# Optimization experiments

Measured on AMD Instinct MI355X. Metric: run time of the kernel, lower is better.

Reference implementation:

```python
import math
import jax, jax.numpy as jnp
from jax import lax

D_MODEL = 1024
BATCH = 16
SEQ = 256
DEPTH = 2
DEC_BATCH = 2
DEC_SEQ = 4096
PAST_LEN = 256

GRID_W = 64
HY_CH = D_MODEL // 2
FILT_BANDS = 16
FILT_EMB = 1 + 2 * FILT_BANDS
FILT_ORDER = 64
FAST_DECAY_PCT = 0.3
SLOW_DECAY_PCT = 1.5
DECAY_TARGET = 1e-2
MAX_DECAY = math.log(DECAY_TARGET) / FAST_DECAY_PCT
MIN_DECAY = math.log(DECAY_TARGET) / SLOW_DECAY_PCT
SHORT_CONV = 3
MLA_HEADS = 4
QK_NOPE = 128
QK_ROPE = 64
V_HEAD = 128
Q_LORA = D_MODEL // 4
KV_LORA = D_MODEL // 8
ROPE_THETA = 10000.0
Q_BLOCK = 128
FN_GROUPS = 8
FN_GROUP_CH = D_MODEL // FN_GROUPS
D_FF = 4 * D_MODEL
ALPHA = (2 * DEPTH) ** 0.25
BETA = (8 * DEPTH) ** -0.25
LN_EPS = 1e-5
RMS_EPS = 1e-6
W_IN0 = 3 * HY_CH + Q_LORA + KV_LORA + QK_ROPE
MIX_OUT0 = HY_CH + MLA_HEADS * V_HEAD


def layer_norm_plain(x):
    xf = x.astype(jnp.float32)
    mu = jnp.mean(xf, axis=-1, keepdims=True)
    var = jnp.mean(jnp.square(xf - mu), axis=-1, keepdims=True)
    return (xf - mu) * lax.rsqrt(var + LN_EPS)


def layer_norm(x, g, b):
    y = layer_norm_plain(x) * g.astype(jnp.float32) + b.astype(jnp.float32)
    return y.astype(x.dtype)


def rms_norm(x, g):
    xf = x.astype(jnp.float32)
    y = xf * lax.rsqrt(jnp.mean(jnp.square(xf), axis=-1, keepdims=True) + RMS_EPS)
    return (y * g.astype(jnp.float32)).astype(x.dtype)


def modulation(cond, w, b):
    m = jax.nn.silu(cond) @ w + b
    return jnp.split(m[:, None, :], 6, axis=-1)


def adaln(x, shift, scale):
    return (layer_norm_plain(x) * (1.0 + scale.astype(jnp.float32)) + shift.astype(jnp.float32)).astype(x.dtype)


def post_residual(x, out, gate, g, b):
    return layer_norm(ALPHA * x + gate * out, g, b)


def short_conv3(x, w, b):
    xp = jnp.pad(x, ((0, 0), (1, 1), (0, 0)))
    return xp[:, :-2] * w[0] + xp[:, 1:-1] * w[1] + xp[:, 2:] * w[2] + b


def hyena_filters(L, w1, b1, freq, w2, b2, w3):
    f32 = jnp.float32
    t = jnp.linspace(0.0, 1.0, L, dtype=f32)[:, None]
    w_ang = 2.0 * math.pi * jnp.arange(L, dtype=f32) / L
    bands = jnp.linspace(1e-4, FILT_BANDS - 1, FILT_BANDS, dtype=f32)
    ang = w_ang[:, None] * bands[None, :]
    z = jnp.concatenate([t, jnp.cos(ang), -jnp.sin(ang)], axis=-1)
    fr = freq.astype(f32)
    h = jnp.sin(fr * (z @ w1.astype(f32) + b1.astype(f32)))
    h = jnp.sin(fr * (h @ w2.astype(f32) + b2.astype(f32)))
    h = h @ w3.astype(f32)
    deltas = jnp.abs(jnp.linspace(MIN_DECAY, MAX_DECAY, HY_CH, dtype=f32))
    decay = jnp.exp(-t * deltas[None, :])
    h = h.reshape(L, 2, HY_CH) * decay[:, None, :]
    h = h / jnp.sum(jnp.abs(h), axis=(0, 1), keepdims=True)
    return h[:, 0], h[:, 1]


def long_conv_bidir(u, h_fwd, h_bwd, skip):
    L = u.shape[1]
    uf = u.astype(jnp.float32)
    k = jnp.concatenate([h_fwd, jnp.zeros((1, HY_CH), jnp.float32), h_bwd[1:][::-1]], axis=0)
    U = jnp.fft.rfft(uf, n=2 * L, axis=1)
    K = jnp.fft.rfft(k, n=2 * L, axis=0)
    y = jnp.fft.irfft(U * K[None], n=2 * L, axis=1)[:, :L]
    return y + uf * skip.astype(jnp.float32)


def hyena_mixer(p, conv_w, conv_b, hf_w1, hf_b1, hf_freq, hf_w2, hf_b2, hf_w3, hf_skip):
    L = p.shape[1]
    p = short_conv3(p, conv_w, conv_b)
    x0, x1, v = jnp.split(p, 3, axis=-1)
    h_fwd, h_bwd = hyena_filters(L, hf_w1, hf_b1, hf_freq, hf_w2, hf_b2, hf_w3)
    v = long_conv_bidir(v * x1, h_fwd, h_bwd, hf_skip).astype(p.dtype)
    return v * x0


def grid_rope_tables(L):
    rows = L // GRID_W
    f32 = jnp.float32
    row = jnp.repeat(jnp.arange(rows, dtype=f32), GRID_W)
    col = jnp.tile(jnp.arange(GRID_W, dtype=f32), rows)
    half = QK_ROPE // 2
    inv = 1.0 / (ROPE_THETA ** (jnp.arange(0, half, 2, dtype=f32) / half))
    ar = row[:, None] * inv[None, :]
    ac = col[:, None] * inv[None, :]
    ang = jnp.stack([ar, ar, ac, ac], axis=1).reshape(L, QK_ROPE)
    return jnp.cos(ang), jnp.sin(ang)


def apply_rope(x, cos, sin):
    xs = x.reshape(x.shape[:-1] + (2, 2, QK_ROPE // 4))
    x1, x2 = xs[..., 0, :], xs[..., 1, :]
    rot = jnp.stack([-x2, x1], axis=-2).reshape(x.shape)
    return (x * cos + rot * sin).astype(x.dtype)


def block_attention(q, k, v):
    b, lq, h, dk = q.shape
    nb = lq // Q_BLOCK
    scale = 1.0 / math.sqrt(dk)
    qb = q.reshape(b, nb, Q_BLOCK, h, dk).transpose(1, 0, 2, 3, 4)

    def attend(q_blk):
        s = jnp.einsum('bqhd,bkhd->bhqk', q_blk, k).astype(jnp.float32) * scale
        p = jax.nn.softmax(s, axis=-1)
        return jnp.einsum('bhqk,bkhd->bqhd', p.astype(v.dtype), v)

    ob = lax.map(attend, qb)
    return ob.transpose(1, 0, 2, 3, 4).reshape(b, lq, h, v.shape[-1])


def mla_query(q_c, q_norm, q_up):
    b, l, _ = q_c.shape
    q = (rms_norm(q_c, q_norm) @ q_up).reshape(b, l, MLA_HEADS, QK_NOPE + QK_ROPE)
    return q[..., :QK_NOPE], q[..., QK_NOPE:]


def mla_attend(q_nope, q_pe, kv_n, k_pe, kv_up):
    b, lk, _ = kv_n.shape
    kv = (kv_n @ kv_up).reshape(b, lk, MLA_HEADS, QK_NOPE + V_HEAD)
    k_nope, v = kv[..., :QK_NOPE], kv[..., QK_NOPE:]
    k_rope = jnp.broadcast_to(k_pe[:, :, None, :], (b, lk, MLA_HEADS, QK_ROPE)).astype(k_nope.dtype)
    k = jnp.concatenate([k_nope, k_rope], axis=-1)
    q = jnp.concatenate([q_nope, q_pe.astype(q_nope.dtype)], axis=-1)
    o = block_attention(q, k, v)
    return o.reshape(o.shape[0], o.shape[1], MLA_HEADS * V_HEAD)


def ab_front(x, mods, w_in, hyena_p):
    h = adaln(x, mods[0], mods[1])
    z = h @ w_in
    hy, q_c, kv_c, k_pe = jnp.split(z, [3 * HY_CH, 3 * HY_CH + Q_LORA, 3 * HY_CH + Q_LORA + KV_LORA], axis=-1)
    y_hy = hyena_mixer(hy, *hyena_p)
    return y_hy, q_c, kv_c, k_pe


def layer_ab_context(x, mods, w_in, hyena_p, mla_p, w_out, g, b):
    q_norm, q_up, kv_norm, kv_up = mla_p
    y_hy, q_c, kv_c, k_pe = ab_front(x, mods, w_in, hyena_p)
    q_nope, q_pe = mla_query(q_c, q_norm, q_up)
    kv_n = rms_norm(kv_c, kv_norm)
    y_mla = mla_attend(q_nope, q_pe, kv_n, k_pe, kv_up)
    out = jnp.concatenate([y_hy, y_mla.astype(y_hy.dtype)], axis=-1) @ w_out
    return post_residual(x, out, mods[2], g, b), kv_n, k_pe


def layer_ab_latent(x, mods, ctx_ckv, ctx_krope, w_in, hyena_p, mla_p, w_out, g, b):
    q_norm, q_up, kv_norm, kv_up = mla_p
    L = x.shape[1]
    y_hy, q_c, kv_c, k_pe = ab_front(x, mods, w_in, hyena_p)
    cos, sin = grid_rope_tables(L)
    q_nope, q_pe = mla_query(q_c, q_norm, q_up)
    q_pe = apply_rope(q_pe, cos[None, :, None, :], sin[None, :, None, :])
    k_pe = apply_rope(k_pe, cos[None], sin[None])
    kv_n = rms_norm(kv_c, kv_norm)
    kv_all = jnp.concatenate([kv_n, ctx_ckv.astype(kv_n.dtype)], axis=1)
    kpe_all = jnp.concatenate([k_pe, ctx_krope.astype(k_pe.dtype)], axis=1)
    y_mla = mla_attend(q_nope, q_pe, kv_all, kpe_all, kv_up)
    out = jnp.concatenate([y_hy, y_mla.astype(y_hy.dtype)], axis=-1) @ w_out
    return post_residual(x, out, mods[2], g, b)


def fourier_mix(h):
    b, l, d = h.shape
    hg = h.astype(jnp.float32).reshape(b, l, FN_GROUPS, FN_GROUP_CH)
    y = jnp.fft.fft2(hg, axes=(1, 3), norm='ortho').real
    return y.reshape(b, l, d).astype(h.dtype)


def layer_c(x, mods, w_out, g, b):
    h = adaln(x, mods[0], mods[1])
    out = fourier_mix(h) @ w_out
    return post_residual(x, out, mods[2], g, b)


def channel_mixer(x, mods, w1, w2, g, b):
    h = adaln(x, mods[3], mods[4])
    out = jnp.square(jax.nn.relu(h @ w1)) @ w2
    return post_residual(x, out, mods[5], g, b)


def setup_inputs(seed: int = 0) -> dict:
    key = jax.random.key(seed)
    ks = iter(jax.random.split(key, 48))
    f32 = jnp.float32

    def nrm(shape, scale):
        return jax.random.normal(next(ks), shape, f32) * scale

    def gain(n):
        return 1.0 + nrm((n,), 0.02)

    d = D_MODEL
    inp = {}
    inp['x_prompt'] = nrm((BATCH, SEQ, d), 1.0)
    inp['x_sample'] = nrm((DEC_BATCH, DEC_SEQ, d), 1.0)
    inp['cache_l0_ckv'] = nrm((DEC_BATCH, PAST_LEN, KV_LORA), 1.0)
    inp['cache_l0_krope'] = nrm((DEC_BATCH, PAST_LEN, QK_ROPE), 1.0)
    inp['c'] = nrm((DEC_BATCH, d), 1.0)
    inp['c_ctx'] = nrm((d,), 1.0)
    inp['l0_ada_w'] = nrm((d, 6 * d), d ** -0.5)
    inp['l0_ada_b'] = nrm((6 * d,), 0.02)
    inp['l0_w_in'] = nrm((d, W_IN0), d ** -0.5)
    inp['l0_conv_w'] = nrm((SHORT_CONV, 3 * HY_CH), SHORT_CONV ** -0.5)
    inp['l0_conv_b'] = nrm((3 * HY_CH,), 0.02)
    inp['l0_hf_w1'] = nrm((FILT_EMB, FILT_ORDER), FILT_EMB ** -0.5)
    inp['l0_hf_b1'] = nrm((FILT_ORDER,), 0.1)
    inp['l0_hf_freq'] = 1.0 + nrm((FILT_ORDER,), 0.1)
    inp['l0_hf_w2'] = nrm((FILT_ORDER, FILT_ORDER), FILT_ORDER ** -0.5)
    inp['l0_hf_b2'] = nrm((FILT_ORDER,), 0.1)
    inp['l0_hf_w3'] = nrm((FILT_ORDER, 2 * HY_CH), FILT_ORDER ** -0.5)
    inp['l0_hf_skip'] = nrm((HY_CH,), 0.5)
    inp['l0_q_norm'] = gain(Q_LORA)
    inp['l0_q_up'] = nrm((Q_LORA, MLA_HEADS * (QK_NOPE + QK_ROPE)), Q_LORA ** -0.5)
    inp['l0_kv_norm'] = gain(KV_LORA)
    inp['l0_kv_up'] = nrm((KV_LORA, MLA_HEADS * (QK_NOPE + V_HEAD)), KV_LORA ** -0.5)
    inp['l0_w_out'] = nrm((MIX_OUT0, d), BETA * MIX_OUT0 ** -0.5)
    inp['l0_ln1_g'] = gain(d)
    inp['l0_ln1_b'] = nrm((d,), 0.02)
    inp['l0_mlp_w1'] = nrm((d, D_FF), d ** -0.5)
    inp['l0_mlp_w2'] = nrm((D_FF, d), BETA * D_FF ** -0.5)
    inp['l0_ln2_g'] = gain(d)
    inp['l0_ln2_b'] = nrm((d,), 0.02)
    inp['l1_ada_w'] = nrm((d, 6 * d), d ** -0.5)
    inp['l1_ada_b'] = nrm((6 * d,), 0.02)
    inp['l1_w_out'] = nrm((d, d), BETA * d ** -0.5)
    inp['l1_ln1_g'] = gain(d)
    inp['l1_ln1_b'] = nrm((d,), 0.02)
    inp['l1_mlp_w1'] = nrm((d, D_FF), d ** -0.5)
    inp['l1_mlp_w2'] = nrm((D_FF, d), BETA * D_FF ** -0.5)
    inp['l1_ln2_g'] = gain(d)
    inp['l1_ln2_b'] = nrm((d,), 0.02)
    return inp


# ... rest of the reference not shown
```

## Files before the change

kernel.hip:

```cpp
#include <hip/hip_runtime.h>
#include <hip/hip_bf16.h>
#include <cstdio>
#include <cstdint>
#include <cmath>
namespace pg8 {
#define PG8_LAS __attribute__((address_space(3)))
typedef unsigned short bf16_t;
typedef short bf16x8 __attribute__((ext_vector_type(8)));
typedef float f32x4 __attribute__((ext_vector_type(4)));
typedef unsigned u32x4 __attribute__((ext_vector_type(4)));
constexpr int BM = 256, BK = 64, HALF = 128, HTB = HALF * BK * 2  , STAGE_BYTES = 8 * HTB, NXCD = 8, WGM = 8;

__host__ __device__ __forceinline__ int lds_byte(int r, int c) { const int st = (r >> 4) * 2 + (c >> 5), rr = r & 15, cc = c & 31, ob = rr * 64 + cc * 2; return st * 1024 + (ob ^ (((ob >> 9) & 1) << 5)); }
__host__ __device__ __forceinline__ void stage_rc(int b, int& R, int& C) { const int st = b / 1024, sb = b % 1024, swz = sb ^ (((sb >> 9) & 1) << 5); R = (st >> 1) * 16 + swz / 64; C = (st & 1) * 32 + (swz % 64) / 2; }
__host__ __device__ __forceinline__ int perm32(int rho) { const int n = rho >> 4, i = rho & 15; return 8 * (i >> 2) + 4 * n + (i & 3); }

struct Unit { int pm, pn; int k0, nt, mode, slab, need, tile; };
struct Gemm { const bf16_t* A; const bf16_t* Bt; int M, N, K; };

struct StaticOrder {
    int nM, nN, nwg, G, c;
    __host__ __device__ void init(int M, int N, int G_, int c_) { nM = M / BM; nN = N / BM; nwg = nM * nN; G = G_; c = c_; }
    __host__ __device__ bool next(int i, Unit& u) const {
        const long L = (long)i * G + c; if (L >= nwg) return false;
        int wgid = (int)L; { const int q = nwg / NXCD, r = nwg % NXCD, xcd = wgid % NXCD, off = wgid / NXCD; wgid = (xcd < r ? xcd * (q + 1) : r * (q + 1) + (xcd - r) * q) + off; }
        const int nig = WGM * nN, gid = wgid / nig, fm = gid * WGM, gsz = (nM - fm) < WGM ? (nM - fm) : WGM;
        u.pm = fm + ((wgid % nig) % gsz); u.pn = (wgid % nig) / gsz; u.k0 = 0; u.nt = 0; u.mode = 0; u.slab = 0; u.need = 0; u.tile = 0; return true;
    }
    static constexpr bool SPLIT = false;
    __device__ __forceinline__ void a_ready(const Unit&) const {}
    __device__ __forceinline__ void done(const Unit&) const {}
};

struct SplitOrder {
    static constexpr bool SPLIT = true;
    int nM, nN, NT, per, c, lo, hi, tf, ns, give_last, P; float* slabs; unsigned* cnt;
    __device__ __forceinline__ void init(int M, int N, int K, int G_, int c_, float* slabs_, unsigned* cnt_) {
        nM = M / BM; nN = N / BM; NT = K / BK; c = c_; slabs = slabs_; cnt = cnt_;
        const int TU = nM * nN * NT; per = (TU + G_ - 1) / G_; per += per & 1;
        lo = c * per; hi = lo + per < TU ? lo + per : TU; if (lo >= TU) { lo = 0; hi = 0; }
        tf = lo / NT; ns = hi > lo ? (hi - 1) / NT - tf + 1 : 0; give_last = (hi % NT) != 0 ? 1 : 0;
        int a = per, b = NT; while (b) { const int t = a % b; a = b; b = t; } P = NT / a;
    }
    __device__ __forceinline__ int giver_index(int j) const { return j - j / P; }
    __device__ __forceinline__ bool next(int i, Unit& u) const {
        if (i >= ns) return false;
        int sidx; if (ns == 1) sidx = 0; else if (give_last && i == 0) sidx = ns - 1; else if (i == ns - 1) sidx = 0; else sidx = i - give_last + 1;
        const int T = tf + sidx, tlo = T * NT, thi = tlo + NT; const int a = lo > tlo ? lo : tlo, b = hi < thi ? hi : thi;
        const int nig = WGM * nN, gid = T / nig, fm = gid * WGM, gsz = (nM - fm) < WGM ? (nM - fm) : WGM;
        u.pm = fm + ((T % nig) % gsz); u.pn = (T % nig) / gsz; u.k0 = a - tlo; u.nt = b - a; u.tile = T;
        if (b != thi) { u.mode = 1; u.slab = giver_index(c); u.need = 0; }
        else if (a != tlo) { const int c0 = tlo / per; u.mode = 2; u.slab = giver_index(c0); u.need = c - c0; }
        else { u.mode = 0; u.slab = 0; u.need = 0; }
        return true;
    }
    __device__ __forceinline__ void a_ready(const Unit&) const {}
    __device__ __forceinline__ void done(const Unit&) const {}
};
__device__ __forceinline__ unsigned cvt_pk_bf16(float lo, float hi) { unsigned r; asm volatile("v_cvt_pk_bf16_f32 %0, %1, %2" : "=v"(r) : "v"(lo), "v"(hi)); return r; }
template <class Epi, class Sched, bool ALIGN_EPI = false, bool SP2 = false, int MF = 4>
__device__ __forceinline__ void gemm_phase(PG8_LAS unsigned char* lds, const Gemm g, const Sched& S, const Epi& E, const int tid) {
    const int wid = __builtin_amdgcn_readfirstlane(tid >> 6), lane = tid & 63, wr = wid >> 2, wc = wid & 3, fr = lane & 15, fq = lane >> 4;
    const int K = g.K, nt = K / BK;
    unsigned voffA[2], voffB[2];
#pragma unroll
    for (int i = 0; i < 2; ++i) { int R, C; stage_rc(tid * 16 + i * 8192, R, C); const int Rb = Epi::PERM ? ((R & ~31) + perm32(R & 31)) : R;
        voffA[i] = (unsigned)(R * K + C) * 2u; voffB[i] = (unsigned)(Rb * K + C) * 2u; }
    const size_t kstep = (size_t)(BK * 2);
    const size_t hstepB = (size_t)HALF * K * 2, tstepB = 2 * hstepB;
    const size_t hstepA = (size_t)(32 * MF) * K * 2, tstepA = 2 * hstepA;
    const unsigned ldsw = (unsigned)wid * 1024u;
    const int aoff = lds_byte(wr * (16 * MF) + fr, fq * 8), boff = lds_byte(wc * 32 + fr, fq * 8);
#define PG8_SA(b, h) (((b) * 2 + (h)) * HTB)
#define PG8_SB(b, h) ((4 + (b) * 2 + (h)) * HTB)
#define PG8_STAGE(bufoff, gbase, voff) do { _Pragma("unroll") for (int _i = 0; _i < 2; ++_i) \
        __builtin_amdgcn_global_load_lds((const unsigned*)((const char*)(gbase) + (voff)[_i]), (PG8_LAS unsigned*)(lds + (bufoff) + ldsw + _i * 8192), 16, 0, 0); } while (0)
#define PG8_LDA(dst, b, h) do { _Pragma("unroll") for (int m = 0; m < MF; ++m) _Pragma("unroll") for (int k = 0; k < 2; ++k) dst[m][k] = *(const PG8_LAS bf16x8*)(lds + PG8_SA(b, h) + aoff + m * 2048 + k * 1024); } while (0)
#define PG8_LDB(dst, b, h) do { _Pragma("unroll") for (int n = 0; n < 2; ++n) _Pragma("unroll") for (int k = 0; k < 2; ++k) dst[n][k] = *(const PG8_LAS bf16x8*)(lds + PG8_SB(b, h) + boff + n * 2048 + k * 1024); } while (0)
#define PG8_MMA(ai, bj, At, Bt) do { __builtin_amdgcn_s_setprio(1); _Pragma("unroll") for (int m = 0; m < MF; ++m) _Pragma("unroll") for (int n = 0; n < 2; ++n) _Pragma("unroll") for (int k = 0; k < 2; ++k) \
        acc[ai][bj][m][n] = __builtin_amdgcn_mfma_f32_16x16x32_bf16(Bt[n][k], At[m][k], acc[ai][bj][m][n], 0, 0, 0); __builtin_amdgcn_s_setprio(0); } while (0)
#define PG8_WAIT_V(n) asm volatile("s_waitcnt vmcnt(" #n ")" ::: "memory")
#define PG8_WAIT_L(n) asm volatile("s_waitcnt lgkmcnt(" #n ")" ::: "memory")
#define PG8_BAR __builtin_amdgcn_s_barrier()
#define PG8_SCHED __builtin_amdgcn_sched_barrier(0)
    Unit cur, nxt; int ui = 0;
    if (!S.next(0, cur)) return;
    f32x4 acc[2][2][4][2];
#pragma unroll
    for (int a = 0; a < 2; ++a)
#pragma unroll
        for (int b = 0; b < 2; ++b)
#pragma unroll
            for (int m = 0; m < 4; ++m)
#pragma unroll
                for (int n = 0; n < 2; ++n) acc[a][b][m][n] = (f32x4){0.f, 0.f, 0.f, 0.f};
    bf16x8 At[4][2], B0[2][2], B1[2][2];
    const char* cA = (const char*)g.A + (size_t)cur.pm * tstepA + (size_t)cur.k0 * kstep; const char* cB = (const char*)g.Bt + (size_t)cur.pn * tstepB + (size_t)cur.k0 * kstep;
    S.a_ready(cur);
    if constexpr (SP2) {
        PG8_STAGE(PG8_SB(0, 0), cB, voffB); PG8_STAGE(PG8_SB(0, 1), cB + hstepB, voffB); PG8_STAGE(PG8_SA(0, 0), cA, voffA); PG8_STAGE(PG8_SA(0, 1), cA + hstepA, voffA);
        if (wr == 1) PG8_BAR;
        PG8_WAIT_V(2); PG8_BAR;
        PG8_STAGE(PG8_SB(1, 0), cB + kstep, voffB); PG8_STAGE(PG8_SA(1, 0), cA + kstep, voffA); PG8_STAGE(PG8_SB(1, 1), cB + hstepB + kstep, voffB);
        PG8_WAIT_V(6); PG8_BAR;
    } else {
        PG8_STAGE(PG8_SB(0, 0), cB, voffB); PG8_STAGE(PG8_SA(0, 0), cA, voffA); PG8_STAGE(PG8_SB(0, 1), cB + hstepB, voffB); PG8_STAGE(PG8_SA(0, 1), cA + hstepA, voffA);
        if (wr == 1) PG8_BAR;
        PG8_WAIT_V(4); PG8_BAR;
        PG8_STAGE(PG8_SB(1, 0), cB + kstep, voffB); PG8_STAGE(PG8_SA(1, 0), cA + kstep, voffA); PG8_STAGE(PG8_SB(1, 1), cB + hstepB + kstep, voffB);
        PG8_WAIT_V(6); PG8_BAR;
    }
// ... 4 lines not shown
        for (int t = 0; t < ntc; t += 2) {
            const bool last = (t == ntc - 2);
            const char* a1 = cA + (size_t)(t + 1) * kstep;
            const char* a2 = last ? nA : cA + (size_t)(t + 2) * kstep; const char* b2 = last ? nB : cB + (size_t)(t + 2) * kstep;
            const char* a3 = a2 + kstep; const char* b3 = b2 + kstep;
            if (last && has_next) S.a_ready(nxt);
            if constexpr (SP2) {
            PG8_LDB(B0, 0, 0); PG8_LDB(B1, 0, 1); PG8_SCHED; PG8_LDA(At, 0, 0); PG8_STAGE(PG8_SA(1, 1), a1 + hstepA, voffA);
            PG8_WAIT_V(8); PG8_WAIT_L(0); PG8_BAR; PG8_MMA(0, 0, At, B0); PG8_MMA(0, 1, At, B1); PG8_BAR; PG8_SCHED;
            PG8_LDA(At, 0, 1); PG8_STAGE(PG8_SB(0, 0), b2, voffB); PG8_STAGE(PG8_SB(0, 1), b2 + hstepB, voffB); PG8_STAGE(PG8_SA(0, 0), a2, voffA);
            PG8_WAIT_V(8); PG8_WAIT_L(0); PG8_BAR; PG8_MMA(1, 0, At, B0); PG8_MMA(1, 1, At, B1); PG8_BAR; PG8_SCHED;
            PG8_LDB(B0, 1, 0); PG8_LDB(B1, 1, 1); PG8_SCHED; PG8_LDA(At, 1, 0); PG8_STAGE(PG8_SA(0, 1), a2 + hstepA, voffA);
            PG8_WAIT_V(8); PG8_WAIT_L(0); PG8_BAR; PG8_MMA(0, 0, At, B0); PG8_MMA(0, 1, At, B1); PG8_BAR; PG8_SCHED;
            PG8_LDA(At, 1, 1); PG8_STAGE(PG8_SB(1, 0), b3, voffB); PG8_STAGE(PG8_SB(1, 1), b3 + hstepB, voffB); PG8_STAGE(PG8_SA(1, 0), a3, voffA);
            PG8_WAIT_V(8); PG8_WAIT_L(0); PG8_BAR; PG8_MMA(1, 0, At, B0); PG8_MMA(1, 1, At, B1); PG8_BAR; PG8_SCHED;
            } else {
            PG8_LDB(B0, 0, 0); PG8_SCHED; PG8_LDA(At, 0, 0); PG8_STAGE(PG8_SA(1, 1), a1 + hstepA, voffA);
            PG8_WAIT_L(8); PG8_BAR; PG8_WAIT_L(0); PG8_MMA(0, 0, At, B0); PG8_BAR; PG8_SCHED;
            PG8_LDB(B1, 0, 1); PG8_STAGE(PG8_SB(0, 0), b2, voffB);
            PG8_BAR; PG8_WAIT_L(0); PG8_MMA(0, 1, At, B1); PG8_BAR;
            PG8_LDA(At, 0, 1); PG8_STAGE(PG8_SA(0, 0), a2, voffA);
            PG8_BAR; PG8_WAIT_L(0); PG8_MMA(1, 0, At, B0); PG8_BAR; PG8_SCHED;
            PG8_STAGE(PG8_SB(0, 1), b2 + hstepB, voffB);
            PG8_WAIT_V(6); PG8_BAR; PG8_MMA(1, 1, At, B1); PG8_BAR;
            PG8_LDB(B0, 1, 0); PG8_SCHED; PG8_LDA(At, 1, 0); PG8_STAGE(PG8_SA(0, 1), a2 + hstepA, voffA);
            PG8_WAIT_L(8); PG8_BAR; PG8_WAIT_L(0); PG8_MMA(0, 0, At, B0); PG8_BAR; PG8_SCHED;
            PG8_LDB(B1, 1, 1); PG8_STAGE(PG8_SB(1, 0), b3, voffB);
            PG8_BAR; PG8_WAIT_L(0); PG8_MMA(0, 1, At, B1); PG8_BAR;
            PG8_LDA(At, 1, 1); PG8_STAGE(PG8_SA(1, 0), a3, voffA);
            PG8_BAR; PG8_WAIT_L(0); PG8_MMA(1, 0, At, B0); PG8_BAR; PG8_SCHED;
            PG8_STAGE(PG8_SB(1, 1), b3 + hstepB, voffB);
            PG8_WAIT_V(6); PG8_BAR; PG8_MMA(1, 1, At, B1); PG8_BAR;
            }
        }
        if constexpr (ALIGN_EPI) { if (wr == 0) PG8_BAR; }
        if constexpr (!Epi::AFTER_DRAIN) {
            Unit eu = cur; eu.pm = __builtin_amdgcn_readfirstlane(cur.pm); eu.pn = __builtin_amdgcn_readfirstlane(cur.pn); eu.slab = __builtin_amdgcn_readfirstlane(cur.slab); eu.tile = __builtin_amdgcn_readfirstlane(cur.tile);
            eu.need = __builtin_amdgcn_readfirstlane(cur.need); eu.mode = __builtin_amdgcn_readfirstlane(cur.mode);
            asm volatile("" : "+s"(eu.pm), "+s"(eu.pn), "+s"(eu.slab), "+s"(eu.tile), "+s"(eu.need), "+s"(eu.mode));
            if constexpr (Sched::SPLIT) {
                if (eu.mode == 1) {
                    const float* sp = S.slabs + (size_t)eu.slab * 65536 + wid * 8192 + lane * 4;
#pragma unroll
                    for (int a = 0; a < 2; ++a)
#pragma unroll
                        for (int b = 0; b < 2; ++b)
#pragma unroll
                            for (int m = 0; m < 4; ++m)
#pragma unroll
                                for (int n = 0; n < 2; ++n) { const f32x4 v = acc[a][b][m][n]; const float* p = sp + (((a * 2 + b) * 4 + m) * 2 + n) * 256;
                                    asm volatile("global_store_dwordx4 %0, %1, off sc1\n\ts_nop 1" :: "v"(p), "v"(v) : "memory"); }
                    asm volatile("s_waitcnt vmcnt(0)" ::: "memory");
                    if (lane == 0) __hip_atomic_fetch_add(S.cnt + eu.tile * 32, 1u, __ATOMIC_RELAXED, __HIP_MEMORY_SCOPE_AGENT);
                } else if (eu.mode == 2) {
                    unsigned sp_ = 0;
                    while ((unsigned)__builtin_amdgcn_readfirstlane(__hip_atomic_load(S.cnt + eu.tile * 32, __ATOMIC_RELAXED, __HIP_MEMORY_SCOPE_AGENT)) < 8u) { __builtin_amdgcn_s_sleep(8); if (++sp_ > (1u << 20)) break; }
                    __builtin_amdgcn_fence(__ATOMIC_ACQUIRE, "agent");
                    E.template run<true>(acc, eu, wr, wc, fr, fq, S.slabs + (size_t)eu.slab * 65536 + wid * 8192 + lane * 4);
                } else E.template run<false>(acc, eu, wr, wc, fr, fq, nullptr);
            } else E.template run<false>(acc, eu, wr, wc, fr, fq, nullptr);
            S.done(cur); }
        if (!has_next) break;
#pragma unroll
        for (int a = 0; a < 2; ++a)
#pragma unroll
            for (int b = 0; b < 2; ++b)
#pragma unroll
                for (int m = 0; m < 4; ++m)
#pragma unroll
                    for (int n = 0; n < 2; ++n) acc[a][b][m][n] = (f32x4){0.f, 0.f, 0.f, 0.f};
        cur = nxt; cA = nA; cB = nB; ++ui;
        if constexpr (ALIGN_EPI) { if (wr == 1) PG8_BAR; }
    }
    PG8_WAIT_V(0);
    if constexpr (!ALIGN_EPI) { if (wr == 0) PG8_BAR; }
    PG8_BAR;
    if constexpr (Epi::AFTER_DRAIN) { E.fused(acc, cur, wr, wc, fr, fq, lds, wid, lane); S.done(cur); }
#undef PG8_SA
#undef PG8_SB
#undef PG8_STAGE
#undef PG8_LDA
#undef PG8_LDB
#undef PG8_MMA
#undef PG8_WAIT_V
#undef PG8_WAIT_L
#undef PG8_BAR
#undef PG8_SCHED
}
}
#ifndef PG8_SP2
#define PG8_SP2 true
#endif
#ifndef PG8_ALIGN
#define PG8_ALIGN true
#endif
#ifndef MK_PER_PHASE
#define MK_PER_PHASE 0
#endif

constexpr int DM = 1024, FF = 4096;
constexpr int LP = 256, BP = 16, LS = 4096, BS = 2, PAST = 256;
constexpr int NP = BP * LP;
constexpr int NSR = BS * LS;
constexpr int MT = NP + NSR;
constexpr int MKV = MT + BS * PAST;
constexpr int LKS = LS + PAST;
constexpr int HY = 512, NH = 4, DQK = 192, DNOPE = 128, DROPE = 64, DVH = 128, QL = 256, KVL = 128;
// ... 208 lines not shown
#pragma unroll
                    for (int e = 0; e < 4; ++e) { const float x = fmaxf(a[e], 0.f), y = fmaxf(b[e], 0.f); a[e] = x * x; b[e] = y * y; }
                    *(u32x4*)(H + (size_t)row * FF + colt + bj * HALF) = pack8(a, b); } }
    }
};
struct EpiFilt {
    static constexpr bool PERM = true, AFTER_DRAIN = false;
    bf16* GRB; float* FTP; float* FPS; float* FPP;
    template <bool SL> __device__ __forceinline__ void run(const f32x4 (&acc)[2][2][4][2], const Unit& u, int wr, int wc, int fr, int fq, const float* slab) const {
        int rl = wr * 64 + fr, clb = wc * 32 + 8 * fq; asm volatile("" : "+v"(rl), "+v"(clb));
        const bool smp = u.pm < 16; const int L = smp ? LS : LP; const float invL1 = 1.f / (float)(L - 1);
#pragma unroll
        for (int bj = 0; bj < 2; ++bj) { const int col0 = u.pn * BM + bj * HALF + clb;
            float asum[8];
#pragma unroll
            for (int e = 0; e < 8; ++e) asum[e] = 0.f;
#pragma unroll
            for (int ai = 0; ai < 2; ++ai)
#pragma unroll
                for (int m = 0; m < 4; ++m) { const int l = (smp ? u.pm * BM : 0) + rl + ai * HALF + m * 16; const float t = (float)l * invL1;
                    const f32x4 a0 = acc[ai][bj][m][0], a1 = acc[ai][bj][m][1]; const float av[8] = {a0[0], a0[1], a0[2], a0[3], a1[0], a1[1], a1[2], a1[3]};
#pragma unroll
                    for (int e = 0; e < 8; ++e) { const int col = col0 + e, ch = col & 511, half = col >> 9;
                        const float delta = fabsf(-3.0701134573253944f + (float)ch * ((-15.350567286626973f + 3.0701134573253944f) / 511.0f));
                        const float val = av[e] * fexp(-t * delta); asum[e] += fabsf(val);
                        if (smp) { bf16* g = GRB + (size_t)ch * 8192; if (half == 0) g[LS - l] = (bf16)f2bf(val); else g[l == 0 ? 0 : LS + l] = (bf16)(l == 0 ? 0u : f2bf(val)); }
                        else FTP[(size_t)col * LP + l] = val; } }
#pragma unroll
            for (int e = 0; e < 8; ++e) { float v = asum[e]; v += __shfl_xor(v, 1); v += __shfl_xor(v, 2); v += __shfl_xor(v, 4); v += __shfl_xor(v, 8); asum[e] = v; }
            if (fr == 0) {
#pragma unroll
                for (int e = 0; e < 8; ++e) { const int col = col0 + e; if (smp) FPS[col * 32 + u.pm * 2 + wr] = asum[e]; else FPP[col * 2 + wr] = asum[e]; } }
        }
    }
};
struct EpiDft {
    static constexpr bool PERM = true, AFTER_DRAIN = false;
    bf16* UV; int L, tokbase;
    template <bool SL> __device__ __forceinline__ void run(const f32x4 (&acc)[2][2][4][2], const Unit& u, int wr, int wc, int fr, int fq, const float* slab) const {
        int rl = wr * 64 + fr, cl = wc * 32 + 8 * fq; asm volatile("" : "+v"(rl), "+v"(cl));
        const int rho0 = u.pm * BM + rl, n0 = u.pn * BM + cl, hl = L >> 1;
#pragma unroll
        for (int ai = 0; ai < 2; ++ai)
#pragma unroll
            for (int m = 0; m < 4; ++m) { const int rho = rho0 + ai * HALF + m * 16; const int part = rho > hl ? 1 : 0; const int k = part ? rho - hl : rho;
#pragma unroll
                for (int bj = 0; bj < 2; ++bj) { const int n = n0 + bj * HALF, b = n >> 10, c = n & 1023;
                    f32x4 a0 = acc[ai][bj][m][0], a1 = acc[ai][bj][m][1]; SLAB_ADD(a0, ai, bj, m, 0); SLAB_ADD(a1, ai, bj, m, 1);
                    bf16* r1 = UV + (size_t)(tokbase + b * L + k) * 2048 + part * 1024 + c;
                    *(u32x4*)r1 = pack8(a0, a1);
                    if (k != 0 && k != hl) { bf16* r2 = UV + (size_t)(tokbase + b * L + (L - k)) * 2048 + part * 1024 + c;
                        *(u32x4*)r2 = part ? pack8(-a0, -a1) : pack8(a0, a1); }
                    else if (part == 0) { unsigned zz = 0u; asm volatile("" : "+v"(zz)); *(u32x4*)(r1 + 1024) = (u32x4){zz, zz, zz, zz}; } } }
    }
};

namespace att {
using bf16x8 = __attribute__((ext_vector_type(8))) short;
using s16x4  = __attribute__((ext_vector_type(4))) short;
using f32x16 = __attribute__((ext_vector_type(16))) float;
constexpr int DK = 192, DV = 128, NW = 8, QBLK = 32, KVBLK = 64;
constexpr float SCALE = 0.07216878364870322f;
constexpr float THR = 8.f;
constexpr int SHM_V = KVBLK * DV * 2, SHM_K = KVBLK * DK * 2, SHM_QR = 2 * SHM_V + 2 * SHM_K + NW * 64 * 4, NQR = 4  , SHM_ATTN = SHM_QR + NW * (12 - NQR) * 1024;
#define KSWZ(row, colB) ((row) * 384 + ((colB) ^ (((row) & 7) << 4)))
#define SBAR() __builtin_amdgcn_sched_barrier(0)
__device__ __forceinline__ int crow(int r, int hi) { return (r & 3) + 8 * (r >> 2) + 4 * hi; }
__device__ __forceinline__ unsigned cvtpk(float lo, float hi) { unsigned r; asm volatile("v_cvt_pk_bf16_f32 %0, %1, %2" : "=v"(r) : "v"(lo), "v"(hi)); return r; }
__device__ __forceinline__ void partialSM(f32x16& p0, f32x16& p1, float& m_reg, float& mn, float& alpha) {
  constexpr float C = SCALE * 1.4426950408889634f;
  float pmax = p0[0];
#pragma unroll
  for (int r = 1; r < 16; ++r) pmax = fmaxf(pmax, p0[r]);
#pragma unroll
  for (int r = 0; r < 16; ++r) pmax = fmaxf(pmax, p1[r]);
  { auto rr = __builtin_amdgcn_permlane32_swap(__float_as_uint(pmax), __float_as_uint(pmax), false, false);
    pmax = fmaxf(__uint_as_float(rr[0]), __uint_as_float(rr[1])); }
  if (__builtin_expect(__all(pmax - m_reg <= THR / SCALE), 1)) { mn = m_reg; alpha = 1.f; }
  else { mn = fmaxf(m_reg, pmax); alpha = __builtin_amdgcn_exp2f((m_reg - mn) * C); m_reg = mn; }
  float mnC = -mn * C;
#pragma unroll
  for (int r = 0; r < 16; ++r) p0[r] = fmaf(p0[r], C, mnC);
#pragma unroll
  for (int r = 0; r < 16; ++r) p1[r] = fmaf(p1[r], C, mnC);
#pragma unroll
  for (int r = 0; r < 16; ++r) p0[r] = __builtin_amdgcn_exp2f(p0[r]);
}
__device__ __forceinline__ void finishSM(f32x16& p0, f32x16& p1, float alpha, float& l_reg, bf16x8& pa0, bf16x8& pa1, bf16x8& pa2, bf16x8& pa3) {
#pragma unroll
  for (int r = 0; r < 16; ++r) p1[r] = __builtin_amdgcn_exp2f(p1[r]);
  float ps = 0;
#pragma unroll
  for (int r = 0; r < 16; ++r) ps += p0[r];
#pragma unroll
  for (int r = 0; r < 16; ++r) ps += p1[r];
  { auto rr = __builtin_amdgcn_permlane32_swap(__float_as_uint(ps), __float_as_uint(ps), false, false);
    ps = __uint_as_float(rr[0]) + __uint_as_float(rr[1]); }
  l_reg = l_reg * alpha + ps;
#define PK4(P, BASE, OUT) do { unsigned a0 = cvtpk(P[BASE + 0], P[BASE + 1]), a1 = cvtpk(P[BASE + 2], P[BASE + 3]);   \
    unsigned b0 = cvtpk(P[BASE + 4], P[BASE + 5]), b1 = cvtpk(P[BASE + 6], P[BASE + 7]);                              \
    auto r0 = __builtin_amdgcn_permlane32_swap(a0, b0, false, false); auto r1 = __builtin_amdgcn_permlane32_swap(a1, b1, false, false); \
    u32x4 w = {r0[0], r1[0], r0[1], r1[1]}; OUT = __builtin_bit_cast(bf16x8, w); } while (0)
  PK4(p0, 0, pa0); PK4(p0, 8, pa1); PK4(p1, 0, pa2); PK4(p1, 8, pa3);
#undef PK4
}
__device__ __forceinline__ void qkt(f32x16& p0, f32x16& p1, const LAS char* Ks, const bf16x8* qr, const LAS char* qrl, int r32, int hi) {
// ... 686 lines not shown
        EpiRes<3, false> E{args.in[I_XP], args.in[I_XS], MODS + 2 * 1024, T, nullptr, nullptr, nullptr};
        pg8::gemm_phase<EpiRes<3, false>, pg8::StaticOrder, PG8_ALIGN, PG8_SP2, 3>(lds, g, S, E, tid);
    }
    SEAM(6);

    if (IN(7)) {
        FRESH();
        asm volatile("; ==== PHASE 7 ====");
        for (int m4 = gw * 4; m4 < MT; m4 += NGW * 4) { const int m = m4 + (lane >> 4); int cl = lane & 15; asm volatile("" : "+v"(cl));
            const float* md = MODS + (size_t)req_of_row(m) * 6144;
            f32x4 v[16]; load_row16(T + (size_t)m * DM, cl, v); ln_affine16(v, args.in[I_LN1G0], args.in[I_LN1B0], cl, STATS + 2 * m);
            adaln_store16(v, md + 3 * 1024, md + 4 * 1024, HB + (size_t)m * DM, cl);
        }
    }
    SEAM(7);

    if (IN(8)) {
        FRESH();
        asm volatile("; ==== PHASE 8 ====");
        pg8::Gemm g{HB, (const bf16*)(ws + WS_W1_0), MT, FF, DM}; pg8::StaticOrder S; S.init(MT, FF, G, bx);
        EpiUp E{(bf16*)(ws + WS_HID)};
        pg8::gemm_phase<EpiUp, pg8::StaticOrder, PG8_ALIGN, PG8_SP2>(lds, g, S, E, tid);
    }
    SEAM(8);

    if (IN(9)) {
        FRESH();
        asm volatile("; ==== PHASE 9 ====");
        pg8::Gemm g{(const bf16*)(ws + WS_HID), (const bf16*)(ws + WS_W2_0), MT, DM, FF}; pg8::StaticOrder S; S.init((MT / 192) * 256, DM, G, bx);
        EpiRes<3, true> E{nullptr, nullptr, MODS + 5 * 1024, T, STATS, args.in[I_LN1G0], args.in[I_LN1B0]};
        pg8::gemm_phase<EpiRes<3, true>, pg8::StaticOrder, PG8_ALIGN, PG8_SP2, 3>(lds, g, S, E, tid);
    }
    SEAM(9);

    if (IN(10)) {
        FRESH();
        asm volatile("; ==== PHASE 10 ====");
        const float* MODS1 = MODS + 3 * 6144;
        for (int it = bx; it < MT / 32; it += G) {
            const int m0 = it * 32; const bool smp = m0 >= NP; const int L = smp ? LS : LP; const int l0 = smp ? (m0 - NP) % LS : m0 % LP; const int seq = smp ? (m0 - NP) / LS : m0 / LP;
            LAS bf16* ht = (LAS bf16*)lds;
            const float* md = MODS1 + (size_t)req_of_row(m0) * 6144;
            { const int i = wave * 4 + (lane >> 4), m = m0 + i; int cl = lane & 15; asm volatile("" : "+v"(cl));
                f32x4 v[16]; load_row16(T + (size_t)m * DM, cl, v); ln_affine16(v, args.in[I_LN2G0], args.in[I_LN2B0], cl, STATS + 2 * m);
                float mean, rstd; row16_stats(v, mean, rstd);
#pragma unroll
                for (int j = 0; j < 16; ++j) { const int c = 4 * cl + 64 * j; const f32x4 sc = *(const f32x4*)(md + 1024 + c), sh = *(const f32x4*)(md + c);
                    const f32x4 h = (v[j] - mean) * rstd * (sc + 1.0f) + sh;
#pragma unroll
                    for (int e = 0; e < 4; ++e) ht[(c + e) * 40 + i] = (bf16)f2bf(h[e]);
                    if ((j & 3) == 3) asm volatile("" ::: "memory"); }
            }
            __syncthreads();
            bf16* HT = HB + (smp ? (size_t)NP * DM + (size_t)seq * DM * LS : (size_t)seq * DM * LP) + l0;
            for (int q = tid; q < 1024 * 4; q += 512) { const int c = q >> 2, part = q & 3; const v4u v = *(const LAS v4u*)(ht + c * 40 + part * 8); *(v4u*)(HT + (size_t)c * L + part * 8) = v; }
            __syncthreads();
        }
        for (size_t i = gt; i < (size_t)LS * LS / 8; i += NGT) {
            const int rho = (int)(i >> 9), l8 = (int)(i & 511) * 8; const int k = rho > 2048 ? rho - 2048 : rho; unsigned w[4];
#pragma unroll
            for (int e = 0; e < 8; e += 2) { const float r0 = (float)((k * (l8 + e)) & 4095) * (1.f / 4096.f), r1 = (float)((k * (l8 + e + 1)) & 4095) * (1.f / 4096.f);
                const float a = (rho > 2048 ? __builtin_amdgcn_sinf(r0) : __builtin_amdgcn_cosf(r0)) * 0.015625f, b = (rho > 2048 ? __builtin_amdgcn_sinf(r1) : __builtin_amdgcn_cosf(r1)) * 0.015625f;
                w[e >> 1] = pk2(a, b); }
            ((v4u*)(ws + WS_D4096))[i] = (v4u){w[0], w[1], w[2], w[3]};
        }
    }
    SEAM(10);

    if (IN(11)) {
        FRESH();
        asm volatile("; ==== PHASE 11 ====");
        { pg8::Gemm g{(const bf16*)(ws + WS_D4096), HB + (size_t)NP * DM, LS, BS * DM, LS}; pg8::SplitOrder S; S.init(LS, BS * DM, LS, G, vcu, SLABS(200), SPLIT_CNT(3));
          EpiDft E{(bf16*)(ws + WS_UV), LS, NP};
          pg8::gemm_phase<EpiDft, pg8::SplitOrder, PG8_ALIGN, PG8_SP2>(lds, g, S, E, tid); }
        { int bx2 = (bx + 128) % G; asm volatile("" : "+s"(bx2)); const int lane2 = fresh_lane(); const int tid = wave * 64 + lane2;
          pg8::Gemm g{(const bf16*)(ws + WS_D256), HB, LP, BP * DM, LP}; pg8::StaticOrder S; S.init(LP, BP * DM, G, bx2);
          EpiDft E{(bf16*)(ws + WS_UV), LP, 0};
          pg8::gemm_phase<EpiDft, pg8::StaticOrder, PG8_ALIGN, PG8_SP2>(lds, g, S, E, tid); }
    }
    SEAM(11);

    if (IN(12)) {
        FRESH();
        asm volatile("; ==== PHASE 12 ====");
        pg8::Gemm g{(const bf16*)(ws + WS_UV), (const bf16*)(ws + WS_WFOLD_T), MT, DM, 2048}; pg8::StaticOrder S; S.init((MT / 192) * 256, DM, G, bx);
        EpiRes<3, true> E{nullptr, nullptr, MODS + 3 * 6144 + 2 * 1024, T, STATS, args.in[I_LN2G0], args.in[I_LN2B0]};
        pg8::gemm_phase<EpiRes<3, true>, pg8::StaticOrder, PG8_ALIGN, PG8_SP2, 3>(lds, g, S, E, tid);
    }
    SEAM(12);

    if (IN(13)) {
        FRESH();
        asm volatile("; ==== PHASE 13 ====");
        for (int m4 = gw * 4; m4 < MT; m4 += NGW * 4) { const int m = m4 + (lane >> 4); int cl = lane & 15; asm volatile("" : "+v"(cl));
            const float* md = MODS + 3 * 6144 + (size_t)req_of_row(m) * 6144;
            f32x4 v[16]; load_row16(T + (size_t)m * DM, cl, v); ln_affine16(v, args.in[I_LN1G1], args.in[I_LN1B1], cl, STATS + 2 * m);
            adaln_store16(v, md + 3 * 1024, md + 4 * 1024, HB + (size_t)m * DM, cl);
        }
    }
    SEAM(13);

    if (IN(14)) {
        FRESH();
        asm volatile("; ==== PHASE 14 ====");
        pg8::Gemm g{HB, (const bf16*)(ws + WS_W1_1), MT, FF, DM}; pg8::StaticOrder S; S.init(MT, FF, G, bx);
        EpiUp E{(bf16*)(ws + WS_HID)};
        pg8::gemm_phase<EpiUp, pg8::StaticOrder, PG8_ALIGN, PG8_SP2>(lds, g, S, E, tid);
    }
    SEAM(14);

    if (IN(15)) {
        FRESH();
        asm volatile("; ==== PHASE 15 ====");
        pg8::Gemm g{(const bf16*)(ws + WS_HID), (const bf16*)(ws + WS_W2_1), MT, DM, FF}; pg8::StaticOrder S; S.init((MT / 192) * 256, DM, G, bx);
        EpiRes<3, true> E{nullptr, nullptr, MODS + 3 * 6144 + 5 * 1024, T, STATS, args.in[I_LN1G1], args.in[I_LN1B1]};
        pg8::gemm_phase<EpiRes<3, true>, pg8::StaticOrder, PG8_ALIGN, PG8_SP2, 3>(lds, g, S, E, tid);
    }
    SEAM(15);

    if (IN(16)) {
        FRESH();
        asm volatile("; ==== PHASE 16 ====");
        for (int m4 = gw * 4; m4 < MT; m4 += NGW * 4) { const int m = m4 + (lane >> 4); int cl = lane & 15; asm volatile("" : "+v"(cl));
            f32x4 v[16]; load_row16(T + (size_t)m * DM, cl, v); ln_affine16(v, args.in[I_LN2G1], args.in[I_LN2B1], cl); store_row16(X + (size_t)m * DM, cl, v);
        }
    }
#undef IN
// ... 39 lines not shown
```

Before: 1.055 ms.

## Replace length-4096 DFT GEMM with half-length even/odd split plus twiddle epilogue

Result: faster. 1.034 ms (-2.0%).

```diff
diff --git a/kernel.hip b/kernel.hip
--- a/kernel.hip
+++ b/kernel.hip
@@ -27,13 +27,13 @@
         const int nig = WGM * nN, gid = wgid / nig, fm = gid * WGM, gsz = (nM - fm) < WGM ? (nM - fm) : WGM;
         u.pm = fm + ((wgid % nig) % gsz); u.pn = (wgid % nig) / gsz; u.k0 = 0; u.nt = 0; u.mode = 0; u.slab = 0; u.need = 0; u.tile = 0; return true;
     }
-    static constexpr bool SPLIT = false;
+    static constexpr bool SPLIT = false, NO_FULL = false;
     __device__ __forceinline__ void a_ready(const Unit&) const {}
     __device__ __forceinline__ void done(const Unit&) const {}
 };
 
 struct SplitOrder {
-    static constexpr bool SPLIT = true;
+    static constexpr bool SPLIT = true, NO_FULL = false;
     int nM, nN, NT, per, c, lo, hi, tf, ns, give_last, P; float* slabs; unsigned* cnt;
     __device__ __forceinline__ void init(int M, int N, int K, int G_, int c_, float* slabs_, unsigned* cnt_) {
         nM = M / BM; nN = N / BM; NT = K / BK; c = c_; slabs = slabs_; cnt = cnt_;
@@ -57,6 +57,7 @@
     __device__ __forceinline__ void a_ready(const Unit&) const {}
     __device__ __forceinline__ void done(const Unit&) const {}
 };
+struct SplitOrderCut : SplitOrder { static constexpr bool NO_FULL = true; };
 __device__ __forceinline__ unsigned cvt_pk_bf16(float lo, float hi) { unsigned r; asm volatile("v_cvt_pk_bf16_f32 %0, %1, %2" : "=v"(r) : "v"(lo), "v"(hi)); return r; }
 template <class Epi, class Sched, bool ALIGN_EPI = false, bool SP2 = false, int MF = 4>
 __device__ __forceinline__ void gemm_phase(PG8_LAS unsigned char* lds, const Gemm g, const Sched& S, const Epi& E, const int tid) {
@@ -167,7 +168,7 @@
                                     asm volatile("global_store_dwordx4 %0, %1, off sc1\n\ts_nop 1" :: "v"(p), "v"(v) : "memory"); }
                     asm volatile("s_waitcnt vmcnt(0)" ::: "memory");
                     if (lane == 0) __hip_atomic_fetch_add(S.cnt + eu.tile * 32, 1u, __ATOMIC_RELAXED, __HIP_MEMORY_SCOPE_AGENT);
-                } else if (eu.mode == 2) {
+                } else if (Sched::NO_FULL || eu.mode == 2) {
                     unsigned sp_ = 0;
                     while ((unsigned)__builtin_amdgcn_readfirstlane(__hip_atomic_load(S.cnt + eu.tile * 32, __ATOMIC_RELAXED, __HIP_MEMORY_SCOPE_AGENT)) < 8u) { __builtin_amdgcn_s_sleep(8); if (++sp_ > (1u << 20)) break; }
                     __builtin_amdgcn_fence(__ATOMIC_ACQUIRE, "agent");
@@ -482,6 +483,42 @@
                     if (k != 0 && k != hl) { bf16* r2 = UV + (size_t)(tokbase + b * L + (L - k)) * 2048 + part * 1024 + c;
                         *(u32x4*)r2 = part ? pack8(-a0, -a1) : pack8(a0, a1); }
                     else if (part == 0) { unsigned zz = 0u; asm volatile("" : "+v"(zz)); *(u32x4*)(r1 + 1024) = (u32x4){zz, zz, zz, zz}; } } }
+    }
+};
+
+struct EpiDft2 {
+    static constexpr bool PERM = true, AFTER_DRAIN = false;
+    bf16* UV;
+    template <bool SL> __device__ __forceinline__ void run(const f32x4 (&acc)[2][2][4][2], const Unit& u, int wr, int wc, int fr, int fq, const float* slab) const {
+        const int le = fresh_lane(); const int fr2 = le & 15, fq2 = le >> 4;
+        const int rl = wr * 64 + fr2, cl = wc * 32 + 8 * fq2;
+        const bool odd = (fr2 & 1) != 0;
+#pragma unroll
+        for (int ai = 0; ai < 2; ++ai)
+#pragma unroll
+            for (int m = 0; m < 4; ++m) { const int rho = u.pm * BM + rl + ai * HALF + m * 16, p = rho >> 1; const float rev = (float)p * (1.f / 4096.f); const float cs = __builtin_amdgcn_cosf(rev), sn = __builtin_amdgcn_sinf(rev);
+#pragma unroll
+                for (int bj = 0; bj < 2; ++bj) { const int n = u.pn * BM + cl + bj * HALF, b = n >> 11, c0 = (n & 2047) >> 1;
+                    f32x4 a0 = acc[ai][bj][m][0], a1 = acc[ai][bj][m][1]; SLAB_ADD(a0, ai, bj, m, 0); SLAB_ADD(a1, ai, bj, m, 1);
+                    const f32x4 E = {a0[0], a0[2], a1[0], a1[2]}, O = {a0[1], a0[3], a1[1], a1[3]};
+                    f32x4 PO; PO[0] = __shfl_xor(O[0], 1); PO[1] = __shfl_xor(O[1], 1); PO[2] = __shfl_xor(O[2], 1); PO[3] = __shfl_xor(O[3], 1);
+                    bf16* base = UV + (size_t)(NP + b * LS) * 2048 + c0;
+                    if (p != 0) {
+                        const f32x4 r1 = odd ? E + PO * sn + O * cs : E + O * cs - PO * sn;
+                        const f32x4 r2 = odd ? PO * sn + O * cs - E : E - O * cs + PO * sn;
+                        const int off = odd ? 1024 : 0;
+                        v2u w1, w2, w1m, w2m; w1.x = cvt_pk_bf16(r1[0], r1[1]); w1.y = cvt_pk_bf16(r1[2], r1[3]); w2.x = cvt_pk_bf16(r2[0], r2[1]); w2.y = cvt_pk_bf16(r2[2], r2[3]);
+                        if (odd) { w1m.x = w1.x ^ 0x80008000u; w1m.y = w1.y ^ 0x80008000u; w2m.x = w2.x ^ 0x80008000u; w2m.y = w2.y ^ 0x80008000u; } else { w1m = w1; w2m = w2; }
+                        *(v2u*)(base + (size_t)p * 2048 + off) = w1; *(v2u*)(base + (size_t)(LS - p) * 2048 + off) = w1m;
+                        *(v2u*)(base + (size_t)(2048 - p) * 2048 + off) = w2; *(v2u*)(base + (size_t)(2048 + p) * 2048 + off) = w2m;
+                    } else if (!odd) {
+                        const f32x4 s0 = E + O, s1 = E - O; v2u w0, w1; w0.x = cvt_pk_bf16(s0[0], s0[1]); w0.y = cvt_pk_bf16(s0[2], s0[3]); w1.x = cvt_pk_bf16(s1[0], s1[1]); w1.y = cvt_pk_bf16(s1[2], s1[3]);
+                        *(v2u*)(base) = w0; *(v2u*)(base + (size_t)2048 * 2048) = w1; *(v2u*)(base + 1024) = (v2u){0u, 0u}; *(v2u*)(base + (size_t)2048 * 2048 + 1024) = (v2u){0u, 0u};
+                    } else {
+                        v2u we, wo; we.x = cvt_pk_bf16(E[0], E[1]); we.y = cvt_pk_bf16(E[2], E[3]); wo.x = cvt_pk_bf16(O[0], O[1]); wo.y = cvt_pk_bf16(O[2], O[3]);
+                        *(v2u*)(base + (size_t)1024 * 2048) = we; *(v2u*)(base + (size_t)3072 * 2048) = we; *(v2u*)(base + (size_t)1024 * 2048 + 1024) = wo;
+                        *(v2u*)(base + (size_t)3072 * 2048 + 1024) = (v2u){wo.x ^ 0x80008000u, wo.y ^ 0x80008000u};
+                    } } }
     }
 };
 
@@ -1274,16 +1311,22 @@
                     if ((j & 3) == 3) asm volatile("" ::: "memory"); }
             }
             __syncthreads();
-            bf16* HT = HB + (smp ? (size_t)NP * DM + (size_t)seq * DM * LS : (size_t)seq * DM * LP) + l0;
-            for (int q = tid; q < 1024 * 4; q += 512) { const int c = q >> 2, part = q & 3; const v4u v = *(const LAS v4u*)(ht + c * 40 + part * 8); *(v4u*)(HT + (size_t)c * L + part * 8) = v; }
+            if (!smp) { bf16* HT = HB + (size_t)seq * DM * LP + l0;
+                for (int q = tid; q < 1024 * 4; q += 512) { const int c = q >> 2, part = q & 3; const v4u v = *(const LAS v4u*)(ht + c * 40 + part * 8); *(v4u*)(HT + (size_t)c * L + part * 8) = v; }
+            } else { bf16* HT2 = HB + (size_t)NP * DM + (size_t)seq * DM * LS + (l0 >> 1);
+                for (int q = tid; q < 1024 * 4; q += 512) { const int c = q >> 2, par = (q >> 1) & 1, hf = q & 1; const LAS bf16* src = ht + c * 40 + 16 * hf + par; v4u v;
+                    v.x = (unsigned)src[0] | ((unsigned)src[2] << 16); v.y = (unsigned)src[4] | ((unsigned)src[6] << 16); v.z = (unsigned)src[8] | ((unsigned)src[10] << 16); v.w = (unsigned)src[12] | ((unsigned)src[14] << 16);
+                    *(v4u*)(HT2 + ((size_t)c * 2 + par) * 2048 + 8 * hf) = v; } }
             __syncthreads();
         }
-        for (size_t i = gt; i < (size_t)LS * LS / 8; i += NGT) {
-            const int rho = (int)(i >> 9), l8 = (int)(i & 511) * 8; const int k = rho > 2048 ? rho - 2048 : rho; unsigned w[4];
-#pragma unroll
-            for (int e = 0; e < 8; e += 2) { const float r0 = (float)((k * (l8 + e)) & 4095) * (1.f / 4096.f), r1 = (float)((k * (l8 + e + 1)) & 4095) * (1.f / 4096.f);
-                const float a = (rho > 2048 ? __builtin_amdgcn_sinf(r0) : __builtin_amdgcn_cosf(r0)) * 0.015625f, b = (rho > 2048 ? __builtin_amdgcn_sinf(r1) : __builtin_amdgcn_cosf(r1)) * 0.015625f;
-                w[e >> 1] = pk2(a, b); }
+        for (int i = gt; i < 2048 * 2048 / 8; i += NGT) {
+            const int rho = i >> 8, l8 = (i & 255) * 8, p = rho >> 1, ty = rho & 1; unsigned w[4];
+#pragma unroll
+            for (int e = 0; e < 8; e += 2) { float a, b2;
+                if (p == 0) { a = 0.015625f; b2 = ty ? -0.015625f : 0.015625f; }
+                else { const float r0 = (float)((p * (l8 + e)) & 2047) * (1.f / 2048.f), r1 = (float)((p * (l8 + e + 1)) & 2047) * (1.f / 2048.f);
+                    a = (ty ? __builtin_amdgcn_sinf(r0) : __builtin_amdgcn_cosf(r0)) * 0.015625f; b2 = (ty ? __builtin_amdgcn_sinf(r1) : __builtin_amdgcn_cosf(r1)) * 0.015625f; }
+                w[e >> 1] = pk2(a, b2); }
             ((v4u*)(ws + WS_D4096))[i] = (v4u){w[0], w[1], w[2], w[3]};
         }
     }
@@ -1292,9 +1335,9 @@
     if (IN(11)) {
         FRESH();
         asm volatile("; ==== PHASE 11 ====");
-        { pg8::Gemm g{(const bf16*)(ws + WS_D4096), HB + (size_t)NP * DM, LS, BS * DM, LS}; pg8::SplitOrder S; S.init(LS, BS * DM, LS, G, vcu, SLABS(200), SPLIT_CNT(3));
-          EpiDft E{(bf16*)(ws + WS_UV), LS, NP};
-          pg8::gemm_phase<EpiDft, pg8::SplitOrder, PG8_ALIGN, PG8_SP2>(lds, g, S, E, tid); }
+        { pg8::Gemm g{(const bf16*)(ws + WS_D4096), HB + (size_t)NP * DM, 2048, 4096, 2048}; pg8::SplitOrderCut S; S.init(2048, 4096, 2048, G, vcu, SLABS(200), SPLIT_CNT(3));
+          EpiDft2 E{(bf16*)(ws + WS_UV)};
+          pg8::gemm_phase<EpiDft2, pg8::SplitOrderCut, PG8_ALIGN, PG8_SP2>(lds, g, S, E, tid); }
         { int bx2 = (bx + 128) % G; asm volatile("" : "+s"(bx2)); const int lane2 = fresh_lane(); const int tid = wave * 64 + lane2;
           pg8::Gemm g{(const bf16*)(ws + WS_D256), HB, LP, BP * DM, LP}; pg8::StaticOrder S; S.init(LP, BP * DM, G, bx2);
           EpiDft E{(bf16*)(ws + WS_UV), LP, 0};
```
